# Performance work log

Measured on AMD Instinct MI355X. Metric: run time of the kernel, lower is better.

## Reference

```python
import jax, jax.numpy as jnp
from jax import lax
import numpy as np

D_MODEL = 1024
BATCH = 8
SEQ = 2048
DEPTH = 1
DEC_BATCH = 128
DEC_SEQ = 4

N_META = 16
EPS = 1e-6
H_A = 8
DK_A = 128
DV_A = 128
D_QK_A = H_A * DK_A
D_A = H_A * DV_A
CONV_W = 4
GDN_CHUNK = 64
GDN_QKV = 2 * D_QK_A + D_A
H_B = 16
N_B = 64
D_B = H_B * N_B
LORA_W = 64
LORA_A = 64
GN_EPS = N_B * 1e-5
RWKV_SHIFT = 3 * D_B + LORA_W + LORA_A + D_B
OFF_GDN_QKV = 0
OFF_GDN_A = OFF_GDN_QKV + GDN_QKV
OFF_GDN_B = OFF_GDN_A + H_A
OFF_GDN_Z = OFF_GDN_B + H_A
OFF_RWKV = OFF_GDN_Z + D_A
OFF_GATE = OFF_RWKV + RWKV_SHIFT
D_IN = OFF_GATE + 2 * D_MODEL


def rmsnorm(x, w):
    xf = x.astype(jnp.float32)
    xf = xf * lax.rsqrt(jnp.mean(xf * xf, axis=-1, keepdims=True) + EPS)
    return (xf * w.astype(jnp.float32)).astype(x.dtype)


def l2norm(x):
    return x * lax.rsqrt(jnp.sum(x * x, axis=-1, keepdims=True) + 1e-6)


def gdn_chunked(q, k, v, g, beta, s0, chunk):
    B, T, H, DK = q.shape
    DV = v.shape[-1]
    n = T // chunk

    def to_chunks(t):
        return jnp.moveaxis(t.reshape((B, n, chunk) + t.shape[2:]), 3, 2)

    q, k, v, g, beta = (to_chunks(t) for t in (q, k, v, g, beta))
    gc = jnp.cumsum(g, axis=-1)
    tril = jnp.tril(jnp.ones((chunk, chunk), dtype=bool))
    strict = jnp.tril(jnp.ones((chunk, chunk), dtype=bool), k=-1)
    diff = gc[..., :, None] - gc[..., None, :]
    decay = jnp.where(tril, jnp.exp(jnp.where(tril, diff, 0.0)), 0.0)
    k_beta = k * beta[..., None]
    v_beta = v * beta[..., None]
    lower = jnp.where(strict, jnp.einsum('bnhik,bnhjk->bnhij', k_beta, k) * decay, 0.0)
    eye = jnp.eye(chunk, dtype=q.dtype)
    t_inv = lax.linalg.triangular_solve(eye + lower, jnp.broadcast_to(eye, lower.shape),
                                        left_side=True, lower=True)
    u = jnp.einsum('bnhij,bnhjv->bnhiv', t_inv, v_beta)
    w = jnp.einsum('bnhij,bnhjk->bnhik', t_inv, k_beta * jnp.exp(gc)[..., None])
    qk = jnp.where(tril, jnp.einsum('bnhik,bnhjk->bnhij', q, k) * decay, 0.0)
    g_last = gc[..., -1]
    k_tail = k * jnp.exp(g_last[..., None] - gc)[..., None]

    def step(s, inp):
        q_c, gc_c, u_c, w_c, qk_c, gl_c, kt_c = inp
        v_new = u_c - jnp.einsum('bhck,bhkv->bhcv', w_c, s)
        o = (jnp.einsum('bhck,bhkv->bhcv', q_c * jnp.exp(gc_c)[..., None], s)
             + jnp.einsum('bhij,bhjv->bhiv', qk_c, v_new))
        s = s * jnp.exp(gl_c)[..., None, None] + jnp.einsum('bhck,bhcv->bhkv', kt_c, v_new)
        return s, o

    xs = tuple(jnp.moveaxis(t, 1, 0) for t in (q, gc, u, w, qk, g_last, k_tail))
    s, o = lax.scan(step, s0, xs)
    o = jnp.transpose(o, (1, 0, 3, 2, 4)).reshape(B, T, H, DV)
    return o, s


def rwkv7_scan(r, w_log, k, v, kk, a, s0):
    def step(s, inp):
        r_t, w_t, k_t, v_t, kk_t, a_t = inp
        sa = jnp.einsum('bhvk,bhk->bhv', s, kk_t)
        s = (s * jnp.exp(w_t)[:, :, None, :] - sa[..., None] * (kk_t * a_t)[:, :, None, :]
             + v_t[..., None] * k_t[:, :, None, :])
        y = jnp.einsum('bhvk,bhk->bhv', s, r_t)
        return s, y

    xs = tuple(jnp.moveaxis(t, 1, 0) for t in (r, w_log, k, v, kk, a))
    s, ys = lax.scan(step, s0, xs)
    return jnp.moveaxis(ys, 0, 1), s


def hybrid_layer(x, x_prev, conv_buf, s_gdn, s_rwkv, front_pad, chunk,
                 ln1_w, w_in, gdn_conv_w, gdn_a_log, gdn_dt_bias, gdn_norm_w, w_out_a,
                 rwkv_mu, rwkv_w0, rwkv_w2, rwkv_a0, rwkv_a2, rwkv_k_k, rwkv_k_a, rwkv_r_k,
                 rwkv_gn_w, rwkv_gn_b, w_out_b, w_out):
    f32 = jnp.float32
    B, T, _ = x.shape
    h = rmsnorm(x, ln1_w)
    p = jnp.einsum('btd,de->bte', h, w_in)

    qkv_raw = p[..., OFF_GDN_QKV:OFF_GDN_A]
    conv_in = jnp.concatenate([conv_buf.astype(p.dtype), qkv_raw], axis=1)
    qkv = conv_in[:, 0:T] * gdn_conv_w[0]
    for i in range(1, CONV_W):
        qkv = qkv + conv_in[:, i:i + T] * gdn_conv_w[i]
    qkv = jax.nn.silu(qkv.astype(f32))
    q = l2norm(qkv[..., :D_QK_A].reshape(B, T, H_A, DK_A)) * (DK_A ** -0.5)
    k = l2norm(qkv[..., D_QK_A:2 * D_QK_A].reshape(B, T, H_A, DK_A))
    v = qkv[..., 2 * D_QK_A:].reshape(B, T, H_A, DV_A)
    g = -jnp.exp(gdn_a_log.astype(f32)) * jax.nn.softplus(
        p[..., OFF_GDN_A:OFF_GDN_B].astype(f32) + gdn_dt_bias.astype(f32))
    beta = jax.nn.sigmoid(p[..., OFF_GDN_B:OFF_GDN_Z].astype(f32))
    pad4 = ((0, 0), (front_pad, 0), (0, 0), (0, 0))
    pad3 = ((0, 0), (front_pad, 0), (0, 0))
    o_a, s_gdn_new = gdn_chunked(jnp.pad(q, pad4), jnp.pad(k, pad4), jnp.pad(v, pad4),
                                 jnp.pad(g, pad3), jnp.pad(beta, pad3), s_gdn.astype(f32), chunk)
    o_a = o_a[:, front_pad:]
    z_a = p[..., OFF_GDN_Z:OFF_RWKV].astype(f32).reshape(B, T, H_A, DV_A)
    o_a = rmsnorm(o_a, gdn_norm_w) * jax.nn.silu(z_a)
    branch_a = jnp.einsum('bte,ed->btd', o_a.reshape(B, T, D_A).astype(x.dtype), w_out_a)

    w_b = w_in[:, OFF_RWKV:OFF_GATE]
    pb = p[..., OFF_RWKV:OFF_GATE]
    pb_first = jnp.einsum('bd,de->be', x_prev.astype(h.dtype), w_b)
    pb_prev = jnp.concatenate([pb_first[:, None].astype(pb.dtype), pb[:, :-1]], axis=1)
    mix = (pb + rwkv_mu * (pb_prev - pb)).astype(f32)
    r = mix[..., 0:D_B]
    kb = mix[..., D_B:2 * D_B]
    vb = mix[..., 2 * D_B:3 * D_B]
    wd = mix[..., 3 * D_B:3 * D_B + LORA_W]
    ad = mix[..., 3 * D_B + LORA_W:3 * D_B + LORA_W + LORA_A]
    z_b = mix[..., 3 * D_B + LORA_W + LORA_A:]
    w_raw = rwkv_w0.astype(f32) + jnp.tanh(wd) @ rwkv_w2.astype(f32)
    w_log = -jnp.exp(-jax.nn.softplus(-w_raw) - 0.5)
    a = jax.nn.sigmoid(rwkv_a0.astype(f32) + ad @ rwkv_a2.astype(f32))
    kk = l2norm((kb * rwkv_k_k.astype(f32)).reshape(B, T, H_B, N_B))
    kb = kb * (1.0 + (a - 1.0) * rwkv_k_a.astype(f32))
    r4 = r.reshape(B, T, H_B, N_B)
    k4 = kb.reshape(B, T, H_B, N_B)
    v4 = vb.reshape(B, T, H_B, N_B)
    y, s_rwkv_new = rwkv7_scan(r4, w_log.reshape(B, T, H_B, N_B), k4, v4, kk,
                               a.reshape(B, T, H_B, N_B), s_rwkv.astype(f32))
    mu = jnp.mean(y, axis=-1, keepdims=True)
    var = jnp.mean(jnp.square(y - mu), axis=-1, keepdims=True)
    yn = (y - mu) * lax.rsqrt(var + GN_EPS)
    yn = yn.reshape(B, T, D_B) * rwkv_gn_w.astype(f32) + rwkv_gn_b.astype(f32)
    bonus = jnp.sum(r4 * k4 * rwkv_r_k.astype(f32), axis=-1, keepdims=True) * v4
    o_b = (yn + bonus.reshape(B, T, D_B)) * jax.nn.silu(z_b)
    branch_b = jnp.einsum('bte,ed->btd', o_b.astype(x.dtype), w_out_b)

    gates = jax.nn.sigmoid(p[..., OFF_GATE:].astype(f32))
    merged = gates[..., :D_MODEL] * branch_a.astype(f32) + gates[..., D_MODEL:] * branch_b.astype(f32)
    x_new = x + jnp.einsum('btd,de->bte', merged.astype(x.dtype), w_out)
    new_state = (s_gdn_new.astype(x.dtype), conv_in[:, T:].astype(x.dtype),
                 s_rwkv_new.astype(x.dtype), h[:, -1])
    return x_new, new_state


def setup_inputs(seed: int = 0) -> dict:
    key = jax.random.key(seed)
    ks = jax.random.split(key, 32)
    f32 = jnp.float32
    nrm = lambda i, shape, s: (jax.random.normal(ks[i], shape, f32) * s)
    dt = jnp.exp(jax.random.uniform(ks[10], (DEPTH, H_A), f32, np.log(1e-3), np.log(1e-1)))
    return {
        "x_prompt": nrm(0, (BATCH, SEQ, D_MODEL), 1.0),
        "x_sample": nrm(1, (DEC_BATCH, DEC_SEQ, D_MODEL), 1.0),
        "state_gdn": nrm(2, (DEPTH, DEC_BATCH, H_A, DK_A, DV_A), 0.1),
        "state_gdn_conv": nrm(3, (DEPTH, DEC_BATCH, CONV_W - 1, GDN_QKV), 1.0),
        "state_rwkv": nrm(4, (DEPTH, DEC_BATCH, H_B, N_B, N_B), 0.1),
        "state_shift": nrm(5, (DEPTH, DEC_BATCH, D_MODEL), 1.0),
        "meta_tokens": nrm(6, (N_META, D_MODEL), 1.0),
        "ln1_w": 1.0 + nrm(7, (DEPTH, D_MODEL), 0.02),
        "w_in": nrm(8, (DEPTH, D_MODEL, D_IN), D_MODEL ** -0.5),
        "gdn_conv_w": nrm(9, (DEPTH, CONV_W, GDN_QKV), CONV_W ** -0.5),
        "gdn_a_log": jnp.log(jax.random.uniform(ks[11], (DEPTH, H_A), f32, 1.0, 16.0)),
        "gdn_dt_bias": dt + jnp.log(-jnp.expm1(-dt)),
        "gdn_norm_w": 1.0 + nrm(12, (DEPTH, DV_A), 0.02),
        "w_out_a": nrm(13, (DEPTH, D_A, D_MODEL), D_A ** -0.5),
        "rwkv_mu": jax.random.uniform(ks[14], (DEPTH, RWKV_SHIFT), f32, 0.0, 1.0),
        "rwkv_w0": jax.random.uniform(ks[15], (DEPTH, D_B), f32, -5.0, 0.5),
        "rwkv_w2": nrm(16, (DEPTH, LORA_W, D_B), 0.1),
        "rwkv_a0": nrm(17, (DEPTH, D_B), 0.1),
        "rwkv_a2": nrm(18, (DEPTH, LORA_A, D_B), 0.1),
        "rwkv_k_k": 0.85 + nrm(19, (DEPTH, D_B), 0.02),
        "rwkv_k_a": 1.0 + nrm(20, (DEPTH, D_B), 0.02),
        "rwkv_r_k": nrm(21, (DEPTH, H_B, N_B), 0.1),
        "rwkv_gn_w": 1.0 + nrm(22, (DEPTH, D_B), 0.02),
        "rwkv_gn_b": nrm(23, (DEPTH, D_B), 0.01),
        "w_out_b": nrm(24, (DEPTH, D_B, D_MODEL), D_B ** -0.5),
        "w_out": nrm(25, (DEPTH, D_MODEL, D_MODEL), D_MODEL ** -0.5),
        "lnf_w": 1.0 + nrm(26, (D_MODEL,), 0.02),
    }


def reference(x_prompt, x_sample, state_gdn, state_gdn_conv, state_rwkv, state_shift,
              meta_tokens, ln1_w, w_in, gdn_conv_w, gdn_a_log, gdn_dt_bias, gdn_norm_w, w_out_a,
              rwkv_mu, rwkv_w0, rwkv_w2, rwkv_a0, rwkv_a2, rwkv_k_k, rwkv_k_a, rwkv_r_k,
              rwkv_gn_w, rwkv_gn_b, w_out_b, w_out, lnf_w):
    dt = x_prompt.dtype
    bp = x_prompt.shape[0]
    xp = jnp.concatenate([jnp.broadcast_to(meta_tokens.astype(dt)[None], (bp, N_META, D_MODEL)),
                          x_prompt], axis=1)
    xs = x_sample
    front_pad = (-N_META) % GDN_CHUNK
    prompt_states = []
    sample_states = []
    for l in range(DEPTH):
        lw = (ln1_w[l], w_in[l], gdn_conv_w[l], gdn_a_log[l], gdn_dt_bias[l], gdn_norm_w[l], w_out_a[l],
              rwkv_mu[l], rwkv_w0[l], rwkv_w2[l], rwkv_a0[l], rwkv_a2[l], rwkv_k_k[l], rwkv_k_a[l],
              rwkv_r_k[l], rwkv_gn_w[l], rwkv_gn_b[l], w_out_b[l], w_out[l])
        xp, st_p = hybrid_layer(xp, jnp.zeros((bp, D_MODEL), dt),
                                jnp.zeros((bp, CONV_W - 1, GDN_QKV), dt),
                                jnp.zeros((bp, H_A, DK_A, DV_A), dt),
                                jnp.zeros((bp, H_B, N_B, N_B), dt),
                                front_pad, GDN_CHUNK, *lw)
        xs, st_s = hybrid_layer(xs, state_shift[l], state_gdn_conv[l], state_gdn[l], state_rwkv[l],
                                0, xs.shape[1], *lw)
# ... rest of the reference not shown
```

## Files before the change

### kernel.hip

```cpp
#include <hip/hip_runtime.h>
#include <hip/hip_cooperative_groups.h>
#include <cstdio>
namespace cg = cooperative_groups;

#define LAS __attribute__((address_space(3)))
typedef unsigned short bf16_t;
typedef short bf16x8 __attribute__((ext_vector_type(8)));
typedef float f32x4 __attribute__((ext_vector_type(4)));
typedef unsigned u32x4 __attribute__((ext_vector_type(4)));
typedef unsigned u32x2 __attribute__((ext_vector_type(2)));

constexpr int D = 1024;
constexpr int NBATCH = 8, SEQ = 2048, NMETA = 16, DECB = 128, DECT = 4;
constexpr int XROWS = NBATCH * SEQ;
constexpr int EX_SAMP = 16, EX_SHIFT = 528, EX_END = 656;
constexpr int HROWS = 17152, HTILES = 67;
constexpr int NSEG = 8, SEGTOK = SEQ / NSEG;
constexpr int CPS = SEGTOK / 64;
constexpr int TPB = SEGTOK / 256;
constexpr int LT_PROMPT = NBATCH * TPB;
constexpr int LEX0 = LT_PROMPT * 256;
constexpr int LROWS = LEX0 + 768;
constexpr int NP = 10496, NPB = 8448, NT_IN = 41, NT_PB = 33;
constexpr int C_A = 3072, C_B = 3080, C_Z = 3088, C_RW = 4112, C_GATE_REF = 8336;
// ... 161 lines not shown
#define PG8_BAR __builtin_amdgcn_s_barrier()
#define PG8_SCHED __builtin_amdgcn_sched_barrier(0)
    Unit cur, nxt; int ui = 0;
    if (!S.next(0, cur)) return;
    f32x4 acc[2][2][4][2];
#pragma unroll
    for (int a = 0; a < 2; ++a)
#pragma unroll
        for (int b = 0; b < 2; ++b)
#pragma unroll
            for (int m = 0; m < 4; ++m)
#pragma unroll
                for (int n = 0; n < 2; ++n) acc[a][b][m][n] = (f32x4){0.f, 0.f, 0.f, 0.f};
    bf16x8 At[4][2], B0[2][2], B1[2][2];
    const char* cA = S.a_ptr(cur); const char* cB = S.b_ptr(cur);
    PG8_STAGE(PG8_SB(0, 0), cB, voffB); PG8_STAGE(PG8_SA(0, 0), cA, voffA); PG8_STAGE(PG8_SB(0, 1), cB + hstep, voffB); PG8_STAGE(PG8_SA(0, 1), cA + hstep, voffA);
    if (wr == 1) PG8_BAR;
    PG8_WAIT_V(4); PG8_BAR;
    PG8_STAGE(PG8_SB(1, 0), cB + kstep, voffB); PG8_STAGE(PG8_SA(1, 0), cA + kstep, voffA); PG8_STAGE(PG8_SB(1, 1), cB + hstep + kstep, voffB);
    PG8_WAIT_V(6); PG8_BAR;
    for (;;) {
        const bool has_next = S.next(ui + 1, nxt);
        const char* nA = has_next ? S.a_ptr(nxt) : cA; const char* nB = has_next ? S.b_ptr(nxt) : cB;
        for (int t = 0; t < nt; t += 2) {
            const bool last = (t == nt - 2);
            const char* a1 = cA + (size_t)(t + 1) * kstep;
            const char* a2 = last ? nA : cA + (size_t)(t + 2) * kstep; const char* b2 = last ? nB : cB + (size_t)(t + 2) * kstep;
            const char* a3 = a2 + kstep; const char* b3 = b2 + kstep;
            PG8_LDB(B0, 0, 0); PG8_SCHED; PG8_LDA(At, 0, 0); PG8_STAGE(PG8_SA(1, 1), a1 + hstep, voffA);
            PG8_WAIT_L(8); PG8_BAR; PG8_WAIT_L(0); PG8_MMA(0, 0, At, B0); PG8_BAR; PG8_SCHED;
            PG8_LDB(B1, 0, 1); PG8_STAGE(PG8_SB(0, 0), b2, voffB);
            PG8_BAR; PG8_WAIT_L(0); PG8_MMA(0, 1, At, B1); PG8_BAR;
            PG8_LDA(At, 0, 1); PG8_STAGE(PG8_SA(0, 0), a2, voffA);
            PG8_BAR; PG8_WAIT_L(0); PG8_MMA(1, 0, At, B0); PG8_BAR; PG8_SCHED;
            PG8_STAGE(PG8_SB(0, 1), b2 + hstep, voffB);
            PG8_WAIT_V(6); PG8_BAR; PG8_MMA(1, 1, At, B1); PG8_BAR;
            PG8_LDB(B0, 1, 0); PG8_SCHED; PG8_LDA(At, 1, 0); PG8_STAGE(PG8_SA(0, 1), a2 + hstep, voffA);
            PG8_WAIT_L(8); PG8_BAR; PG8_WAIT_L(0); PG8_MMA(0, 0, At, B0); PG8_BAR; PG8_SCHED;
            PG8_LDB(B1, 1, 1); PG8_STAGE(PG8_SB(1, 0), b3, voffB);
            PG8_BAR; PG8_WAIT_L(0); PG8_MMA(0, 1, At, B1); PG8_BAR;
            PG8_LDA(At, 1, 1); PG8_STAGE(PG8_SA(1, 0), a3, voffA);
            PG8_BAR; PG8_WAIT_L(0); PG8_MMA(1, 0, At, B0); PG8_BAR; PG8_SCHED;
            PG8_STAGE(PG8_SB(1, 1), b3 + hstep, voffB);
            PG8_WAIT_V(6); PG8_BAR; PG8_MMA(1, 1, At, B1); PG8_BAR;
        }
        E(acc, cur, wr, wc, fr, fq);
        if (!has_next) break;
#pragma unroll
        for (int a = 0; a < 2; ++a)
#pragma unroll
            for (int b = 0; b < 2; ++b)
#pragma unroll
                for (int m = 0; m < 4; ++m)
#pragma unroll
                    for (int n = 0; n < 2; ++n) acc[a][b][m][n] = (f32x4){0.f, 0.f, 0.f, 0.f};
        cur = nxt; cA = nA; cB = nB; ++ui;
    }
    PG8_WAIT_V(0);
    if (wr == 0) PG8_BAR;
    PG8_BAR;
#undef PG8_SA
#undef PG8_SB
#undef PG8_STAGE
#undef PG8_LDA
#undef PG8_LDB
#undef PG8_MMA
#undef PG8_WAIT_V
#undef PG8_WAIT_L
#undef PG8_BAR
#undef PG8_SCHED
}
}
using pg8::Unit;

struct SchedIn {
    pg8::OrderBase ob; int seg; const char* A; const char* B;
    __device__ bool next(int i, Unit& u) const { return ob.nextb(i, u); }
    __device__ const char* a_ptr(const Unit& u) const {
        const int gt = u.pm < LT_PROMPT ? ((u.pm / TPB) * (SEQ / 256) + seg * TPB + (u.pm % TPB)) : (XROWS / 256 + (u.pm - LT_PROMPT));
        return A + (size_t)gt * 256 * D * 2; }
    __device__ const char* b_ptr(const Unit& u) const { return B + (size_t)u.pn * 256 * D * 2; }
};
struct SchedAB {
    pg8::OrderBase ob; const char* A0; const char* A1; const char* B0; const char* B1;
    __device__ bool next(int i, Unit& u) const { const bool ok = ob.nextb(i >> 1, u); u.w = i & 1; return ok; }
    __device__ const char* a_ptr(const Unit& u) const { return (u.w ? A1 : A0) + (size_t)u.pm * 256 * D * 2; }
    __device__ const char* b_ptr(const Unit& u) const { return (u.w ? B1 : B0) + (size_t)u.pn * 256 * D * 2; }
};
struct SchedO {
    pg8::OrderBase ob; const char* A; const char* B;
    __device__ bool next(int i, Unit& u) const { return ob.nextb(i, u); }
    __device__ const char* a_ptr(const Unit& u) const { return A + (size_t)u.pm * 256 * D * 2; }
    __device__ const char* b_ptr(const Unit& u) const { return B + (size_t)u.pn * 256 * D * 2; }
};

struct EpiIn {
    static constexpr bool PERM = true;
    bf16_t* P; bf16_t* gex; float* out; int seg;
    __device__ __forceinline__ void operator()(const f32x4 (&acc)[2][2][4][2], const Unit& u, int wr, int wc, int fr, int fq) const {
        const int lr0 = u.pm * 256 + wr * 64 + fr;
        const int c0 = u.pn * 256 + wc * 32 + 8 * fq;
#pragma unroll
        for (int ai = 0; ai < 2; ++ai)
#pragma unroll
            for (int m = 0; m < 4; ++m) {
                const int lr = lr0 + ai * 128 + m * 16;
                bf16_t* rowp;
                if (u.pn < NT_PB) rowp = P + (size_t)lr * NPB + c0;
                else if (lr < LEX0) { const int b = lr / SEGTOK; const size_t grow = (size_t)b * SEQ + seg * SEGTOK + (lr % SEGTOK); rowp = (bf16_t*)(out + O_YP + grow * D) + (c0 - NPB); }
                else rowp = gex + (size_t)(lr - LEX0) * 2048 + (c0 - NPB);
#pragma unroll
                for (int bj = 0; bj < 2; ++bj) { const f32x4 v0 = acc[ai][bj][m][0], v1 = acc[ai][bj][m][1];
                    u32x4 w; w.x = cvt_pk_bf16(v0[0], v0[1]); w.y = cvt_pk_bf16(v0[2], v0[3]); w.z = cvt_pk_bf16(v1[0], v1[1]); w.w = cvt_pk_bf16(v1[2], v1[3]);
                    *(u32x4*)(rowp + bj * 128) = w; }
            }
    }
};
struct EpiAB {
    static constexpr bool PERM = false;
    float* tmp; bf16_t* merged; const bf16_t* gex; const float* out;
    __device__ __forceinline__ void operator()(const f32x4 (&acc)[2][2][4][2], const Unit& u, int wr, int wc, int fr, int fq) const {
        const int row0 = u.pm * 256 + wr * 64 + fr, col0 = u.pn * 256 + wc * 32 + 4 * fq;
#pragma unroll
        for (int ai = 0; ai < 2; ++ai)
#pragma unroll
            for (int m = 0; m < 4; ++m) {
                const int grow = row0 + ai * 128 + m * 16;
                const bf16_t* gp = (grow < XROWS) ? ((const bf16_t*)(out + O_YP + (size_t)grow * D) + u.w * D) : (gex + (size_t)(grow - XROWS) * 2048 + u.w * D);
#pragma unroll
                for (int bj = 0; bj < 2; ++bj)
#pragma unroll
                    for (int n = 0; n < 2; ++n) {
                        const int c = col0 + bj * 128 + n * 16;
                        const u32x2 g = *(const u32x2*)(gp + c);
                        f32x4 v = acc[ai][bj][m][n];
                        v[0] *= sigm(__uint_as_float(g.x << 16)); v[1] *= sigm(__uint_as_float(g.x & 0xffff0000u));
                        v[2] *= sigm(__uint_as_float(g.y << 16)); v[3] *= sigm(__uint_as_float(g.y & 0xffff0000u));
                        float* tp = tmp + (size_t)grow * D + c;
                        if (u.w == 0) *(f32x4*)tp = v;
                        else { const f32x4 t = *(const f32x4*)tp; v = v + t; u32x2 o; o.x = cvt_pk_bf16(v[0], v[1]); o.y = cvt_pk_bf16(v[2], v[3]); *(u32x2*)(merged + (size_t)grow * D + c) = o; }
                    }
            }
    }
};
struct EpiO {
    static constexpr bool PERM = false;
    float* out; const float* xp; const float* xs;
    __device__ __forceinline__ void operator()(const f32x4 (&acc)[2][2][4][2], const Unit& u, int wr, int wc, int fr, int fq) const {
        const int row0 = u.pm * 256 + wr * 64 + fr, col0 = u.pn * 256 + wc * 32 + 4 * fq;
#pragma unroll
        for (int ai = 0; ai < 2; ++ai)
#pragma unroll
            for (int m = 0; m < 4; ++m) {
                const int grow = row0 + ai * 128 + m * 16;
                const float* xr; float* yr;
                if (grow < XROWS) { xr = xp + (size_t)grow * D; yr = out + O_YP + (size_t)grow * D; }
                else { const int e = grow - XROWS; if (e < EX_SAMP || e >= EX_SHIFT) continue; xr = xs + (size_t)(e - EX_SAMP) * D; yr = out + O_YS + (size_t)(e - EX_SAMP) * D; }
#pragma unroll
                for (int bj = 0; bj < 2; ++bj)
#pragma unroll
                    for (int n = 0; n < 2; ++n) { const int c = col0 + bj * 128 + n * 16; *(f32x4*)(yr + c) = *(const f32x4*)(xr + c) + acc[ai][bj][m][n]; }
            }
    }
};

__device__ __forceinline__ void p0_row(const Params& p, int r, int lane) {
    bf16_t* hrow = (bf16_t*)(p.ws + WS_H) + (size_t)r * D;
    const float* src = nullptr; bool norm = true; float* sh = nullptr;
    if (r < XROWS) { src = p.in[0] + (size_t)r * D; if ((r & (SEQ - 1)) == SEQ - 1) sh = p.out + O_SHIFT_P + (size_t)(r / SEQ) * D; }
    else { const int e = r - XROWS;
        if (e < EX_SAMP) src = p.in[6] + (size_t)e * D;
        else if (e < EX_SHIFT) { src = p.in[1] + (size_t)(e - EX_SAMP) * D; if (((e - EX_SAMP) & 3) == 3) sh = p.out + O_SHIFT_S + (size_t)((e - EX_SAMP) >> 2) * D; }
        else if (e < EX_END) { src = p.in[5] + (size_t)(e - EX_SHIFT) * D; norm = false; } }
    u32x2* o8 = (u32x2*)hrow + lane;
    if (!src) {
#pragma unroll
        for (int j = 0; j < 4; ++j) o8[64 * j] = (u32x2){0u, 0u};
        return; }
    const f32x4* xr = (const f32x4*)src + lane;
    f32x4 v[4]; float ss = 0.f;
#pragma unroll
    for (int j = 0; j < 4; ++j) { v[j] = xr[64 * j]; ss += v[j][0] * v[j][0] + v[j][1] * v[j][1] + v[j][2] * v[j][2] + v[j][3] * v[j][3]; }
    if (norm) {
        const float rs = __builtin_amdgcn_rsqf(wave_sum(ss) * (1.f / D) + 1e-6f);
        const f32x4* wr = (const f32x4*)p.in[7] + lane;
#pragma unroll
        for (int j = 0; j < 4; ++j) v[j] = v[j] * rs * wr[64 * j];
    }
#pragma unroll
    for (int j = 0; j < 4; ++j) { o8[64 * j] = (u32x2){pk2(v[j][0], v[j][1]), pk2(v[j][2], v[j][3])}; if (sh) ((f32x4*)sh)[lane + 64 * j] = v[j]; }
}
template <int MODE> __device__ __forceinline__ void p0_tr_item(const float* W, int N, bf16_t* WT, float* scr, int kb, int nb, int lane) {
    const int k0 = 64 * kb, n0 = 32 * nb;
    const int nn = n0 + (lane & 31);
    int srcc = nn;
    if (MODE == 1) srcc = nn < C_GATE_REF ? nn : (nn < NPB ? -1 : nn - (NPB - C_GATE_REF));
#pragma unroll 8
    for (int i = 0; i < 32; ++i) { const int kk = 2 * i + (lane >> 5); scr[kk * 33 + (lane & 31)] = srcc >= 0 ? W[(size_t)(k0 + kk) * N + srcc] : 0.f; }
    asm volatile("s_waitcnt lgkmcnt(0)" ::: "memory");
    const int c = lane & 7;
#pragma unroll
    for (int j = 0; j < 4; ++j) { const int n = (lane >> 3) + 8 * j; const float* s = scr + (8 * c) * 33 + n;
        u32x4 o; o.x = pk2(s[0 * 33], s[1 * 33]); o.y = pk2(s[2 * 33], s[3 * 33]); o.z = pk2(s[4 * 33], s[5 * 33]); o.w = pk2(s[6 * 33], s[7 * 33]);
        *(u32x4*)(WT + (size_t)(n0 + n) * D + k0 + 8 * c) = o; }
    asm volatile("s_waitcnt lgkmcnt(0)" ::: "memory");
}
__device__ __forceinline__ void phase0(const Params& p, unsigned char* smem) {
    const int tid0 = otid(), wave = tid0 >> 6, lane = tid0 & 63;
    const int gw = obid() * 8 + wave, NGW = gridDim.x * 8;
    float* scr = (float*)smem + wave * (64 * 33);
    constexpr int I_IN = 16 * (NP / 32), I_SQ = 16 * 32;
    for (int it = gw; it < I_IN + 3 * I_SQ; it += NGW) {
        int r = it;
        if (r < I_IN) { p0_tr_item<1>(p.in[8], 10384, (bf16_t*)(p.ws + WS_WT_IN), scr, r / (NP / 32), r % (NP / 32), lane); continue; } r -= I_IN;
        if (r < I_SQ) { p0_tr_item<0>(p.in[13], D, (bf16_t*)(p.ws + WS_WT_A), scr, r / 32, r % 32, lane); continue; } r -= I_SQ;
        if (r < I_SQ) { p0_tr_item<0>(p.in[24], D, (bf16_t*)(p.ws + WS_WT_B), scr, r / 32, r % 32, lane); continue; } r -= I_SQ;
        p0_tr_item<0>(p.in[25], D, (bf16_t*)(p.ws + WS_WT_O), scr, r / 32, r % 32, lane);
    }
    for (int r = gw; r < HROWS; r += NGW) p0_row(p, r, lane);
    {
        float* pk = (float*)(p.ws + WS_PK);
        const int gt = obid() * 512 + tid0, NT = gridDim.x * 512;
#define PKCOPY(off, idx, n) for (int i = gt; i < (n); i += NT) pk[(off) + i] = p.in[idx][i];
        PKCOPY(PK_CONVW, 9, 12288) PKCOPY(PK_ALOG, 10, 8) PKCOPY(PK_DTB, 11, 8) PKCOPY(PK_NORMW, 12, 128) PKCOPY(PK_MU, 14, 4224) PKCOPY(PK_W0, 15, 1024)
        PKCOPY(PK_W2, 16, 65536) PKCOPY(PK_A0, 17, 1024) PKCOPY(PK_A2, 18, 65536) PKCOPY(PK_KK, 19, 1024) PKCOPY(PK_KA, 20, 1024) PKCOPY(PK_RK, 21, 1024)
        PKCOPY(PK_GNW, 22, 1024) PKCOPY(PK_GNB, 23, 1024) PKCOPY(PK_LNF, 26, 1024)
#undef PKCOPY
        bf16_t* w2t = (bf16_t*)(p.ws + WS_W2T); bf16_t* a2t = (bf16_t*)(p.ws + WS_A2T);
        for (int i = gt; i < 65536; i += NT) { const int l = i & 63, c = (i >> 6) & 63, hb = i >> 12;
            w2t[i] = (bf16_t)f2bf(p.in[16][(size_t)l * D + hb * 64 + c]); a2t[i] = (bf16_t)f2bf(p.in[18][(size_t)l * D + hb * 64 + c]); }
    }
}

__device__ __forceinline__ void gdn_item(const Params& p, unsigned char* smem, const float* s_in, float* s_out, const float* halo_in, float* halo_out,
                                         int h, int sl, int rowA, int nA, int rowB, int nB) {
    const int tid = otid(), w = tid >> 6, lane = tid & 63, vl = lane >> 4, kg = lane & 15;
    float* qk_s = (float*)smem; float* v_s = qk_s + 16384; float* o_s = v_s + 2048; float* gb_s = o_s + 2048; float* sst = gb_s + 128;
    const bf16_t* P = (const bf16_t*)(p.ws + WS_P);
    float* ORAW = (float*)(p.ws + WS_ORAW);
    float s[8];
    if (s_in) {
        { const int k = tid >> 2, q4 = tid & 3; const f32x4* src = (const f32x4*)(s_in + (size_t)k * 128 + sl * 32 + q4 * 8); const f32x4 a = src[0], b = src[1];
          float* d = sst + k * 33 + q4 * 8; d[0] = a[0]; d[1] = a[1]; d[2] = a[2]; d[3] = a[3]; d[4] = b[0]; d[5] = b[1]; d[6] = b[2]; d[7] = b[3]; }
        __syncthreads();
#pragma unroll
        for (int j = 0; j < 8; ++j) s[j] = sst[(kg * 8 + j) * 33 + 4 * w + vl];
        __syncthreads();
    } else {
#pragma unroll
        for (int j = 0; j < 8; ++j) s[j] = 0.f;
    }
    int pcol = -1;
    if (tid < 128) pcol = h * 128 + tid; else if (tid < 256) pcol = 1024 + h * 128 + (tid - 128); else if (tid < 288) pcol = 2048 + h * 128 + sl * 32 + (tid - 256);
    float cw0 = 0.f, cw1 = 0.f, cw2 = 0.f, cw3 = 0.f, x1 = 0.f, x2 = 0.f, x3 = 0.f;
    const float* pk = (const float*)(p.ws + WS_PK);
    if (pcol >= 0) { const float* cw = pk + PK_CONVW; cw0 = cw[pcol]; cw1 = cw[3072 + pcol]; cw2 = cw[6144 + pcol]; cw3 = cw[9216 + pcol];
        if (halo_in) { x3 = halo_in[pcol]; x2 = halo_in[3072 + pcol]; x1 = halo_in[6144 + pcol]; } }
    const float nalog = -expf(pk[PK_ALOG + h]), dtb = pk[PK_DTB + h];
#pragma unroll 1
    for (int run = 0; run < 2; ++run) {
        const int rrow = run ? rowB : rowA, rn = run ? nB : nA; const bool wout = run != 0;
#pragma unroll 1
        for (int c0 = 0; c0 < rn; c0 += 64) {
            const int nt = (rn - c0) < 64 ? (rn - c0) : 64; const int row = rrow + c0;
            if (pcol >= 0) {
                const bf16_t* src = P + (size_t)row * NPB + pcol;
                float* dst = tid < 256 ? (qk_s + tid) : (v_s + (tid - 256)); const int dstride = tid < 256 ? 256 : 32;
#pragma unroll 8
                for (int i = 0; i < nt; ++i) { const float x0 = bf2f(src[(size_t)i * NPB]); const float y = cw0 * x3 + cw1 * x2 + cw2 * x1 + cw3 * x0; x3 = x2; x2 = x1; x1 = x0; dst[i * dstride] = silu_(y); }
            } else if (tid < 352) {
                const int i = tid - 288;
                if (i < nt) { const float pa = bf2f(P[(size_t)(row + i) * NPB + C_A + h]), pb = bf2f(P[(size_t)(row + i) * NPB + C_B + h]);
                    gb_s[2 * i] = expf(nalog * softplus_(pa + dtb)); gb_s[2 * i + 1] = sigm(pb); }
            }
            __syncthreads();
#pragma unroll 1
            for (int ii = 0; ii < 8; ++ii) { const int i = w * 8 + ii;
                if (i < nt) {
#pragma unroll
                    for (int which = 0; which < 2; ++which) { float* rp = qk_s + i * 256 + which * 128; const float a = rp[lane], b = rp[lane + 64];
                        const float sc = __builtin_amdgcn_rsqf(wave_sum(a * a + b * b) + 1e-6f) * (which == 0 ? 0.08838834764831845f : 1.f); rp[lane] = a * sc; rp[lane + 64] = b * sc; } } }
            __syncthreads();
#pragma unroll 1
            for (int i = 0; i < nt; ++i) {
                const f32x4 q0 = *(const f32x4*)(qk_s + i * 256 + kg * 8), q1 = *(const f32x4*)(qk_s + i * 256 + kg * 8 + 4);
                const f32x4 k0 = *(const f32x4*)(qk_s + i * 256 + 128 + kg * 8), k1 = *(const f32x4*)(qk_s + i * 256 + 128 + kg * 8 + 4);
                const float vv = v_s[i * 32 + 4 * w + vl], a = gb_s[2 * i], be = gb_s[2 * i + 1];
                float part = k0[0] * s[0] + k0[1] * s[1] + k0[2] * s[2] + k0[3] * s[3] + k1[0] * s[4] + k1[1] * s[5] + k1[2] * s[6] + k1[3] * s[7];
                const float kS = rowsum16(part);
                const float c = be * (vv - a * kS);
                s[0] = a * s[0] + k0[0] * c; s[1] = a * s[1] + k0[1] * c; s[2] = a * s[2] + k0[2] * c; s[3] = a * s[3] + k0[3] * c;
                s[4] = a * s[4] + k1[0] * c; s[5] = a * s[5] + k1[1] * c; s[6] = a * s[6] + k1[2] * c; s[7] = a * s[7] + k1[3] * c;
                float op = q0[0] * s[0] + q0[1] * s[1] + q0[2] * s[2] + q0[3] * s[3] + q1[0] * s[4] + q1[1] * s[5] + q1[2] * s[6] + q1[3] * s[7];
                const float o = rowsum16(op);
                if (kg == 0) o_s[i * 32 + 4 * w + vl] = o;
            }
            __syncthreads();
            if (wout) { const int i = tid >> 3, c4 = (tid & 7) * 4; if (i < nt) *(f32x4*)(ORAW + (size_t)(row + i) * D + h * 128 + sl * 32 + c4) = *(const f32x4*)(o_s + i * 32 + c4); }
        }
    }
    if (pcol >= 0 && (sl == 0 || tid >= 256)) { halo_out[pcol] = x3; halo_out[3072 + pcol] = x2; halo_out[6144 + pcol] = x1; }
#pragma unroll
    for (int j = 0; j < 8; ++j) sst[(kg * 8 + j) * 33 + 4 * w + vl] = s[j];
    __syncthreads();
    { const int k = tid >> 2, q4 = tid & 3; const float* d = sst + k * 33 + q4 * 8; f32x4* dst = (f32x4*)(s_out + (size_t)k * 128 + sl * 32 + q4 * 8);
      dst[0] = (f32x4){d[0], d[1], d[2], d[3]}; dst[1] = (f32x4){d[4], d[5], d[6], d[7]}; }
    __syncthreads();
}

constexpr int RW_W2 = 20544, RW_A2 = 24640;
// ... 880 lines not shown
#define SUB 0
#endif
#define SEN(x) (SUB == 0 || SUB == (x))
    if (SEN(1) && blk < 64) gdn_scan_block(p, seg, smem, blk);
    if (SEN(3) && blk >= 64 && blk < 128) rwkv_scan_block(p, seg, smem, blk - 64);
#ifndef DUP
#define DUP 0
#endif
    if (seg == 0) {
#pragma unroll 1
        for (int it = blk; it < DECB * 8; it += gridDim.x) gdn_sample_item(p, smem, it >> 3, it & 7);
#pragma unroll 1
        for (int it = (blk + 128) & 255; it < DECB; it += gridDim.x) rwkv_sample_item(p, smem, it);
    }
}

__device__ __forceinline__ void phase25(const Params& p, int seg) {
    const int tid0 = otid(); const int lane = tid0 & 63; const int gw = obid() * 8 + (tid0 >> 6), NGW = gridDim.x * 8;
    const bf16_t* P = (const bf16_t*)(p.ws + WS_P);
    const float* ORAW = (const float*)(p.ws + WS_ORAW); const float* YRAW = (const float*)(p.ws + WS_YRAW);
    const bf16_t* C0 = (const bf16_t*)(p.ws + WS_C0); const bf16_t* C1 = (const bf16_t*)(p.ws + WS_C1);
    bf16_t* OA = (bf16_t*)(p.ws + WS_H); bf16_t* OB = (bf16_t*)(p.ws + WS_OB);
    const int nrows = LEX0 + (seg == 0 ? DECB * DECT : 0);
    const int c = lane * 16;
    f32x4 nw[4];
#pragma unroll
    for (int j = 0; j < 4; ++j) nw[j] = *(const f32x4*)((const float*)(p.ws + WS_PK) + PK_NORMW + (c & 127) + 4 * j);
#pragma unroll 1
    for (int rr = LEX0 + gw; rr < nrows; rr += NGW) {
        int lr; size_t grow;
        if (rr < LEX0) { lr = rr; grow = (size_t)(rr / SEGTOK) * SEQ + seg * SEGTOK + (rr % SEGTOK); } else { lr = LEX0 + EX_SAMP + (rr - LEX0); grow = (size_t)XROWS + EX_SAMP + (rr - LEX0); }
        {
            f32x4 o[4]; float ss = 0.f;
#pragma unroll
            for (int j = 0; j < 4; ++j) { o[j] = *(const f32x4*)(ORAW + (size_t)lr * D + c + 4 * j); ss += o[j][0] * o[j][0] + o[j][1] * o[j][1] + o[j][2] * o[j][2] + o[j][3] * o[j][3]; }
            ss += __shfl_xor(ss, 1); ss += __shfl_xor(ss, 2); ss += __shfl_xor(ss, 4);
            const float rs = __builtin_amdgcn_rsqf(ss * (1.f / 128.f) + 1e-6f);
            const u32x4 z0 = *(const u32x4*)(P + (size_t)lr * NPB + C_Z + c), z1 = *(const u32x4*)(P + (size_t)lr * NPB + C_Z + c + 8);
            const unsigned zz[8] = {z0.x, z0.y, z0.z, z0.w, z1.x, z1.y, z1.z, z1.w};
            unsigned ow[8];
#pragma unroll
            for (int j = 0; j < 8; ++j) { const float za = __uint_as_float(zz[j] << 16), zb = __uint_as_float(zz[j] & 0xffff0000u);
                const float a = o[j >> 1][(j & 1) * 2] * rs * nw[j >> 1][(j & 1) * 2] * silu_(za), b = o[j >> 1][(j & 1) * 2 + 1] * rs * nw[j >> 1][(j & 1) * 2 + 1] * silu_(zb);
                ow[j] = pk2(a, b); }
            *(u32x4*)(OA + grow * D + c) = (u32x4){ow[0], ow[1], ow[2], ow[3]}; *(u32x4*)(OA + grow * D + c + 8) = (u32x4){ow[4], ow[5], ow[6], ow[7]};
        }
    }
}

__device__ __forceinline__ void phase_final(const Params& p) {
    const int tid0 = otid(); const int lane = tid0 & 63; const int gw = obid() * 8 + (tid0 >> 6), NGW = gridDim.x * 8;
    const f32x4* wr = (const f32x4*)((const float*)(p.ws + WS_PK) + PK_LNF) + lane;
#pragma unroll 1
    for (int r = gw; r < XROWS + DECB * DECT; r += NGW) {
        f32x4* xr = (f32x4*)(p.out + (size_t)r * D) + lane;
        f32x4 v[4]; float ss = 0.f;
#pragma unroll
        for (int j = 0; j < 4; ++j) { v[j] = xr[64 * j]; ss += v[j][0] * v[j][0] + v[j][1] * v[j][1] + v[j][2] * v[j][2] + v[j][3] * v[j][3]; }
        const float rs = __builtin_amdgcn_rsqf(wave_sum(ss) * (1.f / D) + 1e-6f);
#pragma unroll
        for (int j = 0; j < 4; ++j) xr[64 * j] = v[j] * rs * wr[64 * j];
    }
}

__global__ __launch_bounds__(512, 2) void hybrid_mega(Params p) {
    extern __shared__ __attribute__((aligned(16))) unsigned char smem[];
    cg::grid_group grid = cg::this_grid();
    LAS unsigned char* lds = (LAS unsigned char*)smem;
    const int G = gridDim.x;
    volatile LAS unsigned* xst = (volatile LAS unsigned*)(lds + (LDS_TOTAL - 16));
    if (threadIdx.x == 0) { xst[0] = 0u; xst[1] = 0u; }
    __syncthreads();
    (void)xcd_barrier_post((unsigned*)(p.ws + WS_BAR), xst);
    if (G == 0x7fffffff) grid.sync();
#define GSYNC() do { XcdBarrier xb_; xb_.bar = (unsigned*)(p.ws + WS_BAR); xb_.x = xb_xcc_id(); xb_.st = (volatile LAS unsigned*)((LAS unsigned char*)smem + (LDS_TOTAL - 16)); xcd_barrier(xb_); } while (0)

#ifndef ONLY
#define ONLY 0
#endif
#define EN(x) (ONLY == 0 || ONLY == (x))
    if (EN(1)) phase0(p, smem);
    GSYNC();
#pragma unroll 1
    for (int it = 0; it <= NSEG; ++it) {
        if (it > 0 && EN(3)) phase2(p, it - 1, smem);
        if (it < NSEG && EN(2)) {
            const int seg = it;
            const int cidx = it > 0 ? (obid() + (G >> 1)) % G : obid();
            SchedIn S; S.ob.init(seg == 0 ? LT_PROMPT + 3 : LT_PROMPT, NT_IN, G, cidx); S.seg = seg; S.A = (const char*)(p.ws + WS_H); S.B = (const char*)(p.ws + WS_WT_IN);
            EpiIn E; E.P = (bf16_t*)(p.ws + WS_P); E.gex = (bf16_t*)(p.ws + WS_GEX); E.out = p.out; E.seg = seg;
            pg8::gemm_phase<EpiIn, SchedIn>(lds, D, S, E);
        }
        GSYNC();
        if (it < NSEG) {
            if (EN(8)) { phase_gprep(p, it, smem); phase_rprep(p, it, smem); }
            if (it == 1 && EN(4)) phase25(p, 0);
            GSYNC();
        }
    }
    if (EN(5)) {
        SchedAB S; S.ob.init(HTILES, 4, G, obid()); S.A0 = (const char*)(p.ws + WS_H); S.A1 = (const char*)(p.ws + WS_OB); S.B0 = (const char*)(p.ws + WS_WT_A); S.B1 = (const char*)(p.ws + WS_WT_B);
        EpiAB E; E.tmp = (float*)(p.ws + WS_P); E.merged = (bf16_t*)(p.ws + WS_MG); E.gex = (const bf16_t*)(p.ws + WS_GEX); E.out = p.out;
        pg8::gemm_phase<EpiAB, SchedAB>(lds, D, S, E);
    }
    GSYNC();
    if (EN(6)) {
        SchedO S; S.ob.init(HTILES, 4, G, obid()); S.A = (const char*)(p.ws + WS_MG); S.B = (const char*)(p.ws + WS_WT_O);
        EpiO E; E.out = p.out; E.xp = p.in[0]; E.xs = p.in[1];
        pg8::gemm_phase<EpiO, SchedO>(lds, D, S, E);
    }
    GSYNC();
    if (EN(7)) phase_final(p);
}

extern "C" void kernel_launch(void* const* d_in, const int* in_sizes, int n_in, void* d_out, int out_size, void* d_ws, size_t ws_size, hipStream_t stream) {
    static int grid_blocks = 0;
    constexpr int LDS_BYTES = LDS_TOTAL;
    if (grid_blocks == 0) {
        if (n_in != 27 || ws_size < WS_END) { fprintf(stderr, "kernel_launch: unexpected n_in %d / ws %zu (need %zu)\n", n_in, ws_size, (size_t)WS_END); grid_blocks = -1; return; }
        if (hipFuncSetAttribute((const void*)hybrid_mega, hipFuncAttributeMaxDynamicSharedMemorySize, LDS_BYTES) != hipSuccess) { fprintf(stderr, "kernel_launch: hipFuncSetAttribute failed\n"); grid_blocks = -1; return; }
        int dev = 0, cus = 0, per_cu = 0;
        hipGetDevice(&dev);
        hipDeviceGetAttribute(&cus, hipDeviceAttributeMultiprocessorCount, dev);
        hipOccupancyMaxActiveBlocksPerMultiprocessor(&per_cu, (const void*)hybrid_mega, 512, LDS_BYTES);
        if (per_cu < 1) { fprintf(stderr, "kernel_launch: occupancy query says %d blocks/CU\n", per_cu); per_cu = 1; }
        (void)hipGetLastError();
        grid_blocks = cus;
    }
    if (grid_blocks < 0) return;
    Params p{};
    for (int i = 0; i < 27; ++i) p.in[i] = (const float*)d_in[i];
    p.out = (float*)d_out; p.ws = (unsigned char*)d_ws;
    if (hipMemsetAsync((unsigned char*)d_ws + WS_BAR, 0, 16384, stream) != hipSuccess) { fprintf(stderr, "kernel_launch: memset of the barrier words failed\n"); return; }
    void* args[] = {&p};
    hipError_t e = hipLaunchCooperativeKernel((const void*)hybrid_mega, dim3(grid_blocks), dim3(512), args, LDS_BYTES, stream);
    if (e != hipSuccess) fprintf(stderr, "cooperative launch failed: %s (grid %d)\n", hipGetErrorString(e), grid_blocks);
}
```

Baseline: 1.642 ms.

## Overlap sample-row output GEMMs with prompt segments and specialise prompt RMSNorm

The three sample/meta row tiles of the two output-side GEMMs (gate-merge and W_out) now run early on a dedicated group of 12 blocks, interleaved with the segmented prompt input projection. The final prompt-only GEMMs cover just the prompt tiles, which shortens the tail. Prompt RMSNorm in phase0 becomes a two-rows-per-wave vectorised loop, and the many small parameter-copy loops are merged into one grid-stride loop. The risks are load imbalance from giving 12 blocks a different role in one iteration, plus extra loop iterations and barriers.

```diff
diff --git a/kernel.hip b/kernel.hip
--- a/kernel.hip
+++ b/kernel.hip
@@ -267,14 +267,14 @@
     __device__ const char* b_ptr(const Unit& u) const { return B + (size_t)u.pn * 256 * D * 2; }
 };
 struct SchedAB {
-    pg8::OrderBase ob; const char* A0; const char* A1; const char* B0; const char* B1;
-    __device__ bool next(int i, Unit& u) const { const bool ok = ob.nextb(i >> 1, u); u.w = i & 1; return ok; }
+    pg8::OrderBase ob; int pm0; const char* A0; const char* A1; const char* B0; const char* B1;
+    __device__ bool next(int i, Unit& u) const { const bool ok = ob.nextb(i >> 1, u); u.pm += pm0; u.w = i & 1; return ok; }
     __device__ const char* a_ptr(const Unit& u) const { return (u.w ? A1 : A0) + (size_t)u.pm * 256 * D * 2; }
     __device__ const char* b_ptr(const Unit& u) const { return (u.w ? B1 : B0) + (size_t)u.pn * 256 * D * 2; }
 };
 struct SchedO {
-    pg8::OrderBase ob; const char* A; const char* B;
-    __device__ bool next(int i, Unit& u) const { return ob.nextb(i, u); }
+    pg8::OrderBase ob; int pm0; const char* A; const char* B;
+    __device__ bool next(int i, Unit& u) const { const bool ok = ob.nextb(i, u); u.pm += pm0; return ok; }
     __device__ const char* a_ptr(const Unit& u) const { return A + (size_t)u.pm * 256 * D * 2; }
     __device__ const char* b_ptr(const Unit& u) const { return B + (size_t)u.pn * 256 * D * 2; }
 };
@@ -402,15 +402,49 @@
         if (r < I_SQ) { p0_tr_item<0>(p.in[24], D, (bf16_t*)(p.ws + WS_WT_B), scr, r / 32, r % 32, lane); continue; } r -= I_SQ;
         p0_tr_item<0>(p.in[25], D, (bf16_t*)(p.ws + WS_WT_O), scr, r / 32, r % 32, lane);
     }
-    for (int r = gw; r < HROWS; r += NGW) p0_row(p, r, lane);
+    {
+        const f32x4* lw = (const f32x4*)p.in[7] + lane;
+        f32x4 wv[4];
+#pragma unroll
+        for (int j = 0; j < 4; ++j) wv[j] = lw[64 * j];
+#pragma unroll 1
+        for (int r = gw; r < XROWS; r += 2 * NGW) {
+            const int r1 = r + NGW; const bool has1 = r1 < XROWS;
+            const f32x4* x0 = (const f32x4*)(p.in[0] + (size_t)r * D) + lane; const f32x4* x1 = (const f32x4*)(p.in[0] + (size_t)(has1 ? r1 : r) * D) + lane;
+            f32x4 a[4], b[4]; float s0 = 0.f, s1 = 0.f;
+#pragma unroll
+            for (int j = 0; j < 4; ++j) { a[j] = x0[64 * j]; b[j] = x1[64 * j]; }
+#pragma unroll
+            for (int j = 0; j < 4; ++j) { s0 += a[j][0] * a[j][0] + a[j][1] * a[j][1] + a[j][2] * a[j][2] + a[j][3] * a[j][3]; s1 += b[j][0] * b[j][0] + b[j][1] * b[j][1] + b[j][2] * b[j][2] + b[j][3] * b[j][3]; }
+            const float q0 = __builtin_amdgcn_rsqf(wave_sum(s0) * (1.f / D) + 1e-6f), q1 = __builtin_amdgcn_rsqf(wave_sum(s1) * (1.f / D) + 1e-6f);
+            u32x2* o0 = (u32x2*)((bf16_t*)(p.ws + WS_H) + (size_t)r * D) + lane; u32x2* o1 = (u32x2*)((bf16_t*)(p.ws + WS_H) + (size_t)r1 * D) + lane;
+#pragma unroll
+            for (int j = 0; j < 4; ++j) { a[j] = a[j] * q0 * wv[j]; o0[64 * j] = (u32x2){pk2(a[j][0], a[j][1]), pk2(a[j][2], a[j][3])}; }
+            if ((r & (SEQ - 1)) == SEQ - 1) { f32x4* sh = (f32x4*)(p.out + O_SHIFT_P + (size_t)(r / SEQ) * D) + lane;
+#pragma unroll
+                for (int j = 0; j < 4; ++j) sh[64 * j] = a[j]; }
+            if (has1) {
+#pragma unroll
+                for (int j = 0; j < 4; ++j) { b[j] = b[j] * q1 * wv[j]; o1[64 * j] = (u32x2){pk2(b[j][0], b[j][1]), pk2(b[j][2], b[j][3])}; }
+                if ((r1 & (SEQ - 1)) == SEQ - 1) { f32x4* sh = (f32x4*)(p.out + O_SHIFT_P + (size_t)(r1 / SEQ) * D) + lane;
+#pragma unroll
+                    for (int j = 0; j < 4; ++j) sh[64 * j] = b[j]; }
+            }
+        }
+    }
+    for (int r = XROWS + gw; r < HROWS; r += NGW) p0_row(p, r, lane);
     {
         float* pk = (float*)(p.ws + WS_PK);
         const int gt = obid() * 512 + tid0, NT = gridDim.x * 512;
-#define PKCOPY(off, idx, n) for (int i = gt; i < (n); i += NT) pk[(off) + i] = p.in[idx][i];
-        PKCOPY(PK_CONVW, 9, 12288) PKCOPY(PK_ALOG, 10, 8) PKCOPY(PK_DTB, 11, 8) PKCOPY(PK_NORMW, 12, 128) PKCOPY(PK_MU, 14, 4224) PKCOPY(PK_W0, 15, 1024)
-        PKCOPY(PK_W2, 16, 65536) PKCOPY(PK_A0, 17, 1024) PKCOPY(PK_A2, 18, 65536) PKCOPY(PK_KK, 19, 1024) PKCOPY(PK_KA, 20, 1024) PKCOPY(PK_RK, 21, 1024)
-        PKCOPY(PK_GNW, 22, 1024) PKCOPY(PK_GNB, 23, 1024) PKCOPY(PK_LNF, 26, 1024)
-#undef PKCOPY
+        for (int i = gt; i < PK_END; i += NT) {
+            const float* src; int o;
+            if (i < PK_ALOG) { src = p.in[9]; o = i - PK_CONVW; } else if (i < PK_DTB) { src = p.in[10]; o = i - PK_ALOG; } else if (i < PK_NORMW) { src = p.in[11]; o = i - PK_DTB; }
+            else if (i < PK_MU) { src = p.in[12]; o = i - PK_NORMW; } else if (i < PK_W0) { src = p.in[14]; o = i - PK_MU; } else if (i < PK_W2) { src = p.in[15]; o = i - PK_W0; }
+            else if (i < PK_A0) { src = p.in[16]; o = i - PK_W2; } else if (i < PK_A2) { src = p.in[17]; o = i - PK_A0; } else if (i < PK_KK) { src = p.in[18]; o = i - PK_A2; }
+            else if (i < PK_KA) { src = p.in[19]; o = i - PK_KK; } else if (i < PK_RK) { src = p.in[20]; o = i - PK_KA; } else if (i < PK_GNW) { src = p.in[21]; o = i - PK_RK; }
+            else if (i < PK_GNB) { src = p.in[22]; o = i - PK_GNW; } else if (i < PK_LNF) { src = p.in[23]; o = i - PK_GNB; } else { src = p.in[26]; o = i - PK_LNF; }
+            pk[i] = src[o];
+        }
         bf16_t* w2t = (bf16_t*)(p.ws + WS_W2T); bf16_t* a2t = (bf16_t*)(p.ws + WS_A2T);
         for (int i = gt; i < 65536; i += NT) { const int l = i & 63, c = (i >> 6) & 63, hb = i >> 12;
             w2t[i] = (bf16_t)f2bf(p.in[16][(size_t)l * D + hb * 64 + c]); a2t[i] = (bf16_t)f2bf(p.in[18][(size_t)l * D + hb * 64 + c]); }
@@ -1457,12 +1491,30 @@
     if (EN(1)) phase0(p, smem);
     GSYNC();
 #pragma unroll 1
-    for (int it = 0; it <= NSEG; ++it) {
-        if (it > 0 && EN(3)) phase2(p, it - 1, smem);
-        if (it < NSEG && EN(2)) {
+    for (int it = 0; it <= NSEG + 2; ++it) {
+        const int xblk = obid() - (G - 12);
+        const bool xrole = xblk >= 0;
+        if (it > 0 && it <= NSEG && EN(3)) phase2(p, it - 1, smem);
+        if (((it == 2 && xrole) || it == NSEG + 1) && EN(5)) {
+            const bool ex = it == 2;
+            SchedAB S; S.ob.init(ex ? 3 : XROWS / 256, 4, ex ? 12 : G, ex ? xblk : obid()); S.pm0 = ex ? XROWS / 256 : 0;
+            S.A0 = (const char*)(p.ws + WS_H); S.A1 = (const char*)(p.ws + WS_OB); S.B0 = (const char*)(p.ws + WS_WT_A); S.B1 = (const char*)(p.ws + WS_WT_B);
+            EpiAB E; E.tmp = ex ? (float*)(p.ws + WS_YRAW) - (size_t)XROWS * D : (float*)(p.ws + WS_P); E.merged = ex ? (bf16_t*)(p.ws + WS_C0) - (size_t)XROWS * D : (bf16_t*)(p.ws + WS_MG);
+            E.gex = (const bf16_t*)(p.ws + WS_GEX); E.out = p.out;
+            pg8::gemm_phase<EpiAB, SchedAB>(lds, D, S, E);
+        }
+        if (((it == 3 && xrole) || it == NSEG + 2) && EN(6)) {
+            const bool ex = it == 3;
+            SchedO S; S.ob.init(ex ? 3 : XROWS / 256, 4, ex ? 12 : G, ex ? xblk : obid()); S.pm0 = ex ? XROWS / 256 : 0;
+            S.A = ex ? (const char*)((bf16_t*)(p.ws + WS_C0) - (size_t)XROWS * D) : (const char*)(p.ws + WS_MG); S.B = (const char*)(p.ws + WS_WT_O);
+            EpiO E; E.out = p.out; E.xp = p.in[0]; E.xs = p.in[1];
+            pg8::gemm_phase<EpiO, SchedO>(lds, D, S, E);
+        }
+        if (it < NSEG && EN(2) && !(it == 2 && xrole)) {
             const int seg = it;
-            const int cidx = it > 0 ? (obid() + (G >> 1)) % G : obid();
-            SchedIn S; S.ob.init(seg == 0 ? LT_PROMPT + 3 : LT_PROMPT, NT_IN, G, cidx); S.seg = seg; S.A = (const char*)(p.ws + WS_H); S.B = (const char*)(p.ws + WS_WT_IN);
+            const int Gp = it == 2 ? G - 12 : G;
+            const int cidx = it > 0 ? (obid() + (Gp >> 1)) % Gp : obid();
+            SchedIn S; S.ob.init(seg == 0 ? LT_PROMPT + 3 : LT_PROMPT, NT_IN, Gp, cidx); S.seg = seg; S.A = (const char*)(p.ws + WS_H); S.B = (const char*)(p.ws + WS_WT_IN);
             EpiIn E; E.P = (bf16_t*)(p.ws + WS_P); E.gex = (bf16_t*)(p.ws + WS_GEX); E.out = p.out; E.seg = seg;
             pg8::gemm_phase<EpiIn, SchedIn>(lds, D, S, E);
         }
@@ -1473,18 +1525,6 @@
             GSYNC();
         }
     }
-    if (EN(5)) {
-        SchedAB S; S.ob.init(HTILES, 4, G, obid()); S.A0 = (const char*)(p.ws + WS_H); S.A1 = (const char*)(p.ws + WS_OB); S.B0 = (const char*)(p.ws + WS_WT_A); S.B1 = (const char*)(p.ws + WS_WT_B);
-        EpiAB E; E.tmp = (float*)(p.ws + WS_P); E.merged = (bf16_t*)(p.ws + WS_MG); E.gex = (const bf16_t*)(p.ws + WS_GEX); E.out = p.out;
-        pg8::gemm_phase<EpiAB, SchedAB>(lds, D, S, E);
-    }
-    GSYNC();
-    if (EN(6)) {
-        SchedO S; S.ob.init(HTILES, 4, G, obid()); S.A = (const char*)(p.ws + WS_MG); S.B = (const char*)(p.ws + WS_WT_O);
-        EpiO E; E.out = p.out; E.xp = p.in[0]; E.xs = p.in[1];
-        pg8::gemm_phase<EpiO, SchedO>(lds, D, S, E);
-    }
-    GSYNC();
     if (EN(7)) phase_final(p);
 }
 
```

Result: faster. 1.606 ms (-2.2%).
